# Performance work log

Hardware: AMD Instinct MI355X
Metric: run time of the kernel (lower is better)

Reference implementation:

```python
"""Hybrid latent-token backbone for a diffusion / flow-matching generator (DEPTH interleaved layers).

Inputs:  x (BATCH, SEQ, D_MODEL) noisy latent tokens on a raster grid of width GRID_W,
         c (BATCH, D_MODEL) per-sample conditioning vector,
         ctx (BATCH, CTX_LEN, D_MODEL) context tokens (un-noised prefix of the same trunk),
         c_ctx (D_MODEL,) learned constant conditioning vector for context tokens,
         plus all layer parameters.
Output:  latent stream (BATCH, SEQ, D_MODEL).

Layer i: [half-step SwiGLU] -> [token mixer (i mod 2): 0 = bidirectional HGRN2, 1 = chunked spatial-gating MLP]
         -> [half-step SwiGLU]; every sub-layer is adaLN-modulated and post-normalised with DeepNorm:
         x <- LayerNorm(alpha * x + gate * sublayer(x * (1 + scale) + shift)).
"""
import jax, jax.numpy as jnp
from jax import lax

D_MODEL = 1024
BATCH = 32
SEQ = 2048
DEPTH = 2

GRID_W = 64
CTX_LEN = 256
N_MIXERS = 2
N_HGRN = (DEPTH + N_MIXERS - 1) // N_MIXERS
N_CMLP = DEPTH // N_MIXERS
HG_HEADS = 8
HG_DK = D_MODEL // HG_HEADS
HG_DV = D_MODEL // HG_HEADS
HG_CHUNK = 64
CM_CHUNK = 128
CM_GROUPS = 8
CM_INNER = 3 * D_MODEL
FFN_HIDDEN = ((8 * D_MODEL // 3 + 127) // 128) * 128
DN_ALPHA = (2 * DEPTH) ** 0.25
DN_BETA = (8 * DEPTH) ** -0.25
LN_EPS = 1e-5
RMS_EPS = 1e-6
N_MOD = 9


def layer_norm(x, g, b):
    xf = x.astype(jnp.float32)
    mu = jnp.mean(xf, axis=-1, keepdims=True)
    var = jnp.mean(jnp.square(xf - mu), axis=-1, keepdims=True)
    return ((xf - mu) * lax.rsqrt(var + LN_EPS) * g + b).astype(x.dtype)


def modulation(cond, w_mod, b_mod):
    m = jax.nn.silu(cond) @ w_mod + b_mod
    return m.reshape(m.shape[:-1] + (N_MOD, D_MODEL))


def modulate(x, m, k):
    return x * (1 + m[..., 3 * k + 1, :]) + m[..., 3 * k, :]


def post_norm_update(x, y, m, k, g, b):
    return layer_norm(DN_ALPHA * x + m[..., 3 * k + 2, :] * y, g, b)


def swiglu(h, w_in, w_out):
    gate, up = jnp.split(h @ w_in, 2, axis=-1)
    return (jax.nn.silu(gate) * up) @ w_out


def macaron_half_ffn(x, m, k, w_in, w_out, g, b):
    return post_norm_update(x, 0.5 * swiglu(modulate(x, m, k), w_in, w_out), m, k, g, b)


def gla_chunkwise(q, k, v, logf, s0):
    """Per-channel gated linear recurrence S_t = diag(f_t) S_{t-1} + k_t v_t^T, o_t = S_t^T q_t.
    q, k, logf: (B, H, L, dk); v: (B, H, L, dv); s0: (B, H, dk, dv). Chunkwise form, float32."""
    bsz, nh, length, dk = q.shape
    dv = v.shape[-1]
    n = length // HG_CHUNK

    def blocks(t):
        return t.reshape(bsz, nh, n, HG_CHUNK, t.shape[-1]).transpose(2, 0, 1, 3, 4)

    q, k, v, logf = blocks(q), blocks(k), blocks(v), blocks(logf)
    b = jnp.cumsum(logf, axis=-2)
    b_last = b[..., -1:, :]
    q_in = q * jnp.exp(b)
    k_in = k * jnp.exp(-b)
    k_out = k * jnp.exp(b_last - b)
    lower = jnp.tril(jnp.ones((HG_CHUNK, HG_CHUNK), dtype=bool))
    scores = jnp.where(lower, jnp.einsum('nbhtd,nbhsd->nbhts', q_in, k_in), 0.0)
    o_intra = jnp.einsum('nbhts,nbhse->nbhte', scores, v)
    kv_chunk = jnp.einsum('nbhsd,nbhse->nbhde', k_out, v)
    decay_chunk = jnp.exp(b_last[..., 0, :])

    def step(state, xs):
        q_c, dec_c, kv_c = xs
        o_c = jnp.einsum('bhtd,bhde->bhte', q_c, state)
        return dec_c[..., None] * state + kv_c, o_c

    s_final, o_inter = lax.scan(step, s0, (q_in, decay_chunk, kv_chunk))
    o = (o_intra + o_inter).transpose(1, 2, 0, 3, 4).reshape(bsz, nh, length, dv)
    return o, s_final


def hgrn2_project(h, w_in, lb):
    bsz, length, _ = h.shape
    p = (h @ w_in).astype(jnp.float32)
    p = p.reshape(bsz, length, 5, HG_HEADS, HG_DK).transpose(2, 0, 3, 1, 4)
    q = jax.nn.silu(p[0])
    i = p[1]
    lbb = lb[:, None]
    f = lbb + (1 - lbb) * jax.nn.sigmoid(p[2:4])
    return q, i, 1 - f, jnp.log(f), p[4]


def hgrn2_readout(o, g, norm_w, w_out):
    bsz, nh, length, dv = o.shape
    o = o * lax.rsqrt(jnp.mean(o * o, axis=-1, keepdims=True) + RMS_EPS) * norm_w
    o = o * jax.nn.silu(g)
    return o.transpose(0, 2, 1, 3).reshape(bsz, length, nh * dv).astype(w_out.dtype) @ w_out


def hgrn2_mixer(hx, hc, w_in, lb, norm_w, w_out, ctx_out):
    """Bidirectional HGRN2. Context: own forward + backward scans from zero state.
    Latent: each direction starts from that direction's final context state."""
    qx, ix, kx, lfx, gx = hgrn2_project(hx, w_in, lb)
    qc, ic, kc, lfc, gc = hgrn2_project(hc, w_in, lb)
    s0 = jnp.zeros((hc.shape[0], HG_HEADS, HG_DK, HG_DV), jnp.float32)
    rev = lambda t: jnp.flip(t, axis=2)
    oc_f, sc_f = gla_chunkwise(qc, kc[0], ic, lfc[0], s0)
    oc_b, sc_b = gla_chunkwise(rev(qc), rev(kc[1]), rev(ic), rev(lfc[1]), s0)
    ox_f, _ = gla_chunkwise(qx, kx[0], ix, lfx[0], sc_f)
    ox_b, _ = gla_chunkwise(rev(qx), rev(kx[1]), rev(ix), rev(lfx[1]), sc_b)
    yx = hgrn2_readout(ox_f + rev(ox_b), gx, norm_w, w_out)
    yc = hgrn2_readout(oc_f + rev(oc_b), gc, norm_w, w_out) if ctx_out else None
    return yx, yc


def chunk_mlp(h, n_chunks, w_in, v_g, v_b, w_s, b_s, w_out):
    """gMLP spatial gating inside chunks of CM_CHUNK positions, full (bidirectional) W_s per group.
    h: (B, L, D); w_s: (G, C, C); b_s: (G, C)."""
    bsz, length, _ = h.shape
    u, v = jnp.split(jax.nn.gelu(h @ w_in), 2, axis=-1)
    v = layer_norm(v, v_g, v_b)
    v = v.reshape(bsz, n_chunks, CM_CHUNK, CM_GROUPS, CM_INNER // CM_GROUPS)
    v = jnp.einsum('gts,bnsgc->bntgc', w_s, v) + b_s.T[None, None, :, :, None]
    return (u * v.reshape(bsz, length, CM_INNER)) @ w_out


def setup_inputs(seed: int = 0) -> dict:
    key = jax.random.key(seed)
    ks = jax.random.split(key, 24)
    nrm = lambda k, shape, s: jax.random.normal(k, shape, jnp.float32) * s
    d = D_MODEL
    return {
        "x": nrm(ks[0], (BATCH, SEQ, d), 1.0),
        "c": nrm(ks[1], (BATCH, d), 1.0),
        "ctx": nrm(ks[2], (BATCH, CTX_LEN, d), 1.0),
        "c_ctx": nrm(ks[3], (d,), 1.0),
        "mod_w": nrm(ks[4], (DEPTH, d, N_MOD * d), 0.5 * d ** -0.5),
        "mod_b": nrm(ks[5], (DEPTH, N_MOD * d), 0.02),
        "ln_g": 1.0 + nrm(ks[6], (DEPTH, 3, d), 0.02),
        "ln_b": nrm(ks[7], (DEPTH, 3, d), 0.02),
        "ffn_w_in": nrm(ks[8], (DEPTH, 2, d, 2 * FFN_HIDDEN), d ** -0.5),
        "ffn_w_out": nrm(ks[9], (DEPTH, 2, FFN_HIDDEN, d), DN_BETA * FFN_HIDDEN ** -0.5),
        "hg_w_in": nrm(ks[10], (N_HGRN, d, 5 * d), d ** -0.5),
        "hg_lower_bounds": nrm(ks[11], (2, DEPTH + 1, d), 0.1),
        "hg_norm_w": 1.0 + nrm(ks[12], (N_HGRN, HG_DV), 0.02),
        "hg_w_out": nrm(ks[13], (N_HGRN, d, d), DN_BETA * d ** -0.5),
        "cm_w_in": nrm(ks[14], (N_CMLP, d, 2 * CM_INNER), d ** -0.5),
        "cm_v_g": 1.0 + nrm(ks[15], (N_CMLP, CM_INNER), 0.02),
        "cm_v_b": nrm(ks[16], (N_CMLP, CM_INNER), 0.02),
        "cm_w_s": nrm(ks[17], (N_CMLP, CM_GROUPS, CM_CHUNK, CM_CHUNK), CM_CHUNK ** -0.5),
        "cm_b_s": 1.0 + nrm(ks[18], (N_CMLP, CM_GROUPS, CM_CHUNK), 0.02),
        "cm_w_out": nrm(ks[19], (N_CMLP, CM_INNER, d), DN_BETA * CM_INNER ** -0.5),
    }


def reference(x, c, ctx, c_ctx, mod_w, mod_b, ln_g, ln_b, ffn_w_in, ffn_w_out,
              hg_w_in, hg_lower_bounds, hg_norm_w, hg_w_out,
              cm_w_in, cm_v_g, cm_v_b, cm_w_s, cm_b_s, cm_w_out):
    rows = x.shape[1] // GRID_W
    n_lat_chunks = rows // (CM_CHUNK // GRID_W)
    n_ctx_chunks = ctx.shape[1] // CM_CHUNK
    lb_all = jnp.cumsum(jax.nn.softmax(hg_lower_bounds.astype(jnp.float32), axis=1), axis=1)
    for i in range(DEPTH):
        last = i == DEPTH - 1
        kind = i % N_MIXERS
        j = i // N_MIXERS
        ctx_needed = (not last) or kind == 0
        mx = modulation(c, mod_w[i], mod_b[i])[:, None]
        x = macaron_half_ffn(x, mx, 0, ffn_w_in[i, 0], ffn_w_out[i, 0], ln_g[i, 0], ln_b[i, 0])
        if ctx_needed:
            mc = modulation(c_ctx, mod_w[i], mod_b[i])
            ctx = macaron_half_ffn(ctx, mc, 0, ffn_w_in[i, 0], ffn_w_out[i, 0], ln_g[i, 0], ln_b[i, 0])
        hx = modulate(x, mx, 1)
        if kind == 0:
            lb = lb_all[:, i].reshape(2, HG_HEADS, 1, HG_DK)
            yx, yc = hgrn2_mixer(hx, modulate(ctx, mc, 1), hg_w_in[j], lb, hg_norm_w[j], hg_w_out[j],
                                 ctx_out=not last)
        else:
            yx = chunk_mlp(hx, n_lat_chunks, cm_w_in[j], cm_v_g[j], cm_v_b[j], cm_w_s[j], cm_b_s[j], cm_w_out[j])
            yc = None if last else chunk_mlp(modulate(ctx, mc, 1), n_ctx_chunks, cm_w_in[j], cm_v_g[j],
                                             cm_v_b[j], cm_w_s[j], cm_b_s[j], cm_w_out[j])
        x = post_norm_update(x, yx, mx, 1, ln_g[i, 1], ln_b[i, 1])
        x = macaron_half_ffn(x, mx, 2, ffn_w_in[i, 1], ffn_w_out[i, 1], ln_g[i, 2], ln_b[i, 2])
        if not last:
            ctx = post_norm_update(ctx, yc, mc, 1, ln_g[i, 1], ln_b[i, 1])
            ctx = macaron_half_ffn(ctx, mc, 2, ffn_w_in[i, 1], ffn_w_out[i, 1], ln_g[i, 2], ln_b[i, 2])
    return x
```

## Files before the change

kernel.hip:

```cpp
#include <hip/hip_runtime.h>
#include <hip/hip_cooperative_groups.h>
#include <cstdio>
#include <cstdint>
namespace cg = cooperative_groups;

#define LAS __attribute__((address_space(3)))
typedef unsigned short bf16_t;
typedef short bf16x8 __attribute__((ext_vector_type(8)));
typedef float f32x4 __attribute__((ext_vector_type(4)));
typedef float f32x2 __attribute__((ext_vector_type(2)));
typedef unsigned u32x4 __attribute__((ext_vector_type(4)));
typedef unsigned u32x2 __attribute__((ext_vector_type(2)));

constexpr int D = 1024, NB = 32, SEQ = 2048, CTXL = 256;
constexpr int MX = NB * SEQ;
constexpr int MC = NB * CTXL;
constexpr int MT = MX + MC;
constexpr int FH = 2816, HG5 = 5 * D, CMI = 3072, NMOD = 9;
constexpr float DN_ALPHA = 1.41421356237309515f;
constexpr float LN_EPS = 1e-5f, RMS_EPS = 1e-6f;
constexpr int LDS_BYTES = 149504;
constexpr int NTHREADS = 512;

constexpr size_t WS_MOD = 0;
constexpr size_t WS_LB = WS_MOD + (size_t)2 * 33 * 9216 * 4;
constexpr size_t WS_FIN = WS_LB + 2 * 1024 * 4;
constexpr size_t WS_FOUT = WS_FIN + (size_t)4 * 5632 * 1024 * 2;
constexpr size_t WS_HIN = WS_FOUT + (size_t)4 * 1024 * 2816 * 2;
constexpr size_t WS_HOUT = WS_HIN + (size_t)5120 * 1024 * 2;
constexpr size_t WS_CIN = WS_HOUT + (size_t)1024 * 1024 * 2;
constexpr size_t WS_COUT = WS_CIN + (size_t)6144 * 1024 * 2;
constexpr size_t WS_WSB = WS_COUT + (size_t)1024 * 3072 * 2;
constexpr size_t WS_A0 = WS_WSB + (size_t)8 * 128 * 128 * 2;
constexpr size_t WS_BIG = WS_A0 + (size_t)MT * 1024 * 2;
constexpr size_t WS_END = WS_BIG + (size_t)MX * 6144 * 2;

struct Params {
    const float* in[20];
    float* out;
    unsigned char* ws;
    int ph_lo, ph_hi;
};

__device__ __forceinline__ unsigned cvt_pk_bf16(float lo, float hi) { unsigned r; asm volatile("v_cvt_pk_bf16_f32 %0, %1, %2" : "=v"(r) : "v"(lo), "v"(hi)); return r; }
__device__ __forceinline__ int opaque_tid() { int t = threadIdx.x; asm volatile("" : "+v"(t)); return t; }
__device__ __forceinline__ float bf_lo(unsigned u) { return __uint_as_float(u << 16); }
__device__ __forceinline__ float bf_hi(unsigned u) { return __uint_as_float(u & 0xffff0000u); }
__device__ __forceinline__ float wave_sum(float v) {
#pragma unroll
    for (int o = 1; o < 64; o <<= 1) v += __shfl_xor(v, o);
    return v;
}
__device__ __forceinline__ float sigmoid_f(float x) { return __builtin_amdgcn_rcpf(1.f + __expf(-x)); }
__device__ __forceinline__ float silu_f(float x) { return x * sigmoid_f(x); }
__device__ __forceinline__ float gelu_tanh_f(float x) { const float u = 0.7978845608028654f * (x + 0.044715f * x * x * x); return x * sigmoid_f(2.f * u); }

namespace pg8 {
constexpr int BM = 256, BK = 64, HALF = 128, HTB = HALF * BK * 2, STAGE_BYTES = 8 * HTB, NXCD = 8, WGM = 8;
__host__ __device__ __forceinline__ int lds_byte(int r, int c) { const int st = (r >> 4) * 2 + (c >> 5), rr = r & 15, cc = c & 31, ob = rr * 64 + cc * 2; return st * 1024 + (ob ^ (((ob >> 9) & 1) << 5)); }
__host__ __device__ __forceinline__ void stage_rc(int b, int& R, int& C) { const int st = b / 1024, sb = b % 1024, swz = sb ^ (((sb >> 9) & 1) << 5); R = (st >> 1) * 16 + swz / 64; C = (st & 1) * 32 + (swz % 64) / 2; }
__host__ __device__ __forceinline__ int perm32(int rho) { const int n = rho >> 4, i = rho & 15; return 8 * (i >> 2) + 4 * n + (i & 3); }

struct Unit { int pm, pn; };
struct Gemm { const bf16_t* A; int lda; const bf16_t* Bt; int M, N, K; };

struct StaticOrder {
    int nM, nN, nwg, G, c;
    __device__ void init(int M, int N, int G_, int c_) { nM = M / BM; nN = N / BM; nwg = nM * nN; G = G_; c = c_; }
    __device__ bool next(int i, Unit& u) const {
        const long L = (long)i * G + c; if (L >= nwg) return false;
        int wgid = (int)L; { const int q = nwg / NXCD, r = nwg % NXCD, xcd = wgid % NXCD, off = wgid / NXCD; wgid = (xcd < r ? xcd * (q + 1) : r * (q + 1) + (xcd - r) * q) + off; }
        const int nig = WGM * nN, gid = wgid / nig, fm = gid * WGM, gsz = (nM - fm) < WGM ? (nM - fm) : WGM;
        u.pm = fm + ((wgid % nig) % gsz); u.pn = (wgid % nig) / gsz; return true;
    }
};

template <int MODE> struct Epi {
    bf16_t* O; int ldo; const float* lb;
    __device__ __forceinline__ void operator()(const f32x4 (&acc)[2][2][4][2], const Unit& u, int wr, int wc, int fr, int fq) const {
        const int row0 = u.pm * BM + wr * 64 + fr;
        if constexpr (MODE == 1) {
            const int col0 = u.pn * 128 + wc * 32 + 8 * fq;
#pragma unroll
            for (int ai = 0; ai < 2; ++ai)
#pragma unroll
                for (int m = 0; m < 4; ++m) {
                    const f32x4 g0 = acc[ai][0][m][0], g1 = acc[ai][0][m][1], u0 = acc[ai][1][m][0], u1 = acc[ai][1][m][1];
                    u32x4 o;
                    o.x = cvt_pk_bf16(silu_f(g0[0]) * u0[0], silu_f(g0[1]) * u0[1]);
                    o.y = cvt_pk_bf16(silu_f(g0[2]) * u0[2], silu_f(g0[3]) * u0[3]);
                    o.z = cvt_pk_bf16(silu_f(g1[0]) * u1[0], silu_f(g1[1]) * u1[1]);
                    o.w = cvt_pk_bf16(silu_f(g1[2]) * u1[2], silu_f(g1[3]) * u1[3]);
                    *(u32x4*)(O + (size_t)(row0 + ai * HALF + m * 16) * ldo + col0) = o;
                    __builtin_amdgcn_sched_barrier(0);
                }
        } else {
            const int seg = u.pn >> 2;
#pragma unroll
            for (int bj = 0; bj < 2; ++bj) {
                const int col0 = u.pn * BM + bj * HALF + wc * 32 + 8 * fq;
                f32x4 l0 = {0.f, 0.f, 0.f, 0.f}, l1 = {0.f, 0.f, 0.f, 0.f};
                if (MODE == 2 && (seg == 2 || seg == 3)) { const float* lp = lb + (seg - 2) * 1024 + (col0 & 1023); l0 = *(const f32x4*)lp; l1 = *(const f32x4*)(lp + 4); }
#pragma unroll
                for (int ai = 0; ai < 2; ++ai)
#pragma unroll
                    for (int m = 0; m < 4; ++m) {
                        f32x4 v0 = acc[ai][bj][m][0], v1 = acc[ai][bj][m][1];
                        if constexpr (MODE == 3) {
#pragma unroll
                            for (int i = 0; i < 4; ++i) { v0[i] = gelu_tanh_f(v0[i]); v1[i] = gelu_tanh_f(v1[i]); }
                        }
                        if constexpr (MODE == 2) {
                            if (seg == 0 || seg == 4) {
#pragma unroll
                                for (int i = 0; i < 4; ++i) { v0[i] = silu_f(v0[i]); v1[i] = silu_f(v1[i]); }
                            } else if (seg >= 2) {
#pragma unroll
                                for (int i = 0; i < 4; ++i) {
                                    v0[i] = __logf(l0[i] + (1.f - l0[i]) * sigmoid_f(v0[i]));
                                    v1[i] = __logf(l1[i] + (1.f - l1[i]) * sigmoid_f(v1[i]));
                                }
                            }
                        }
                        u32x4 o;
                        o.x = cvt_pk_bf16(v0[0], v0[1]); o.y = cvt_pk_bf16(v0[2], v0[3]); o.z = cvt_pk_bf16(v1[0], v1[1]); o.w = cvt_pk_bf16(v1[2], v1[3]);
                        *(u32x4*)(O + (size_t)(row0 + ai * HALF + m * 16) * ldo + col0) = o;
                        __builtin_amdgcn_sched_barrier(0);
                    }
            }
        }
    }
};

template <class EpiT>
__device__ __forceinline__ void gemm_phase(LAS unsigned char* lds, const Gemm g, const StaticOrder& S, const EpiT& E) {
    const int tid = opaque_tid(), wid = __builtin_amdgcn_readfirstlane(tid >> 6), lane = tid & 63, wr = wid >> 2, wc = wid & 3, fr = lane & 15, fq = lane >> 4;
    const int K = g.K, nt = K / BK, lda = g.lda;
    unsigned voffA[2], voffB[2];
#pragma unroll
    for (int i = 0; i < 2; ++i) { int R, C; stage_rc(tid * 16 + i * 8192, R, C); const int Rb = (R & ~31) + perm32(R & 31);
        voffA[i] = (unsigned)(R * lda + C) * 2u; voffB[i] = (unsigned)(Rb * K + C) * 2u; }
    const size_t kstep = (size_t)(BK * 2);
    const size_t hstepA = (size_t)HALF * lda * 2, hstepB = (size_t)HALF * K * 2;
    const size_t tstepA = 2 * hstepA, tstepB = 2 * hstepB;
    const unsigned ldsw = (unsigned)wid * 1024u;
    const int aoff = lds_byte(wr * 64 + fr, fq * 8), boff = lds_byte(wc * 32 + fr, fq * 8);
#define PG8_SA(b, h) (((b) * 2 + (h)) * HTB)
#define PG8_SB(b, h) ((4 + (b) * 2 + (h)) * HTB)
#define PG8_STAGE(bufoff, gbase, voff) do { _Pragma("unroll") for (int _i = 0; _i < 2; ++_i) \
        __builtin_amdgcn_global_load_lds((const unsigned*)((const char*)(gbase) + (voff)[_i]), (LAS unsigned*)(lds + (bufoff) + ldsw + _i * 8192), 16, 0, 0); } while (0)
#define PG8_LDA(dst, b, h) do { _Pragma("unroll") for (int m = 0; m < 4; ++m) _Pragma("unroll") for (int k = 0; k < 2; ++k) dst[m][k] = *(const LAS bf16x8*)(lds + PG8_SA(b, h) + aoff + m * 2048 + k * 1024); } while (0)
#define PG8_LDB(dst, b, h) do { _Pragma("unroll") for (int n = 0; n < 2; ++n) _Pragma("unroll") for (int k = 0; k < 2; ++k) dst[n][k] = *(const LAS bf16x8*)(lds + PG8_SB(b, h) + boff + n * 2048 + k * 1024); } while (0)
#define PG8_MMA(ai, bj, At, Bt) do { __builtin_amdgcn_s_setprio(1); _Pragma("unroll") for (int m = 0; m < 4; ++m) _Pragma("unroll") for (int n = 0; n < 2; ++n) _Pragma("unroll") for (int k = 0; k < 2; ++k) \
        acc[ai][bj][m][n] = __builtin_amdgcn_mfma_f32_16x16x32_bf16(Bt[n][k], At[m][k], acc[ai][bj][m][n], 0, 0, 0); __builtin_amdgcn_s_setprio(0); } while (0)
#define PG8_WAIT_V(n) asm volatile("s_waitcnt vmcnt(" #n ")" ::: "memory")
#define PG8_WAIT_L(n) asm volatile("s_waitcnt lgkmcnt(" #n ")" ::: "memory")
#define PG8_BAR __builtin_amdgcn_s_barrier()
#define PG8_SCHED __builtin_amdgcn_sched_barrier(0)
    Unit cur, nxt; int ui = 0;
    if (!S.next(0, cur)) return;
    f32x4 acc[2][2][4][2];
#pragma unroll
    for (int a = 0; a < 2; ++a)
#pragma unroll
        for (int b = 0; b < 2; ++b)
#pragma unroll
            for (int m = 0; m < 4; ++m)
#pragma unroll
                for (int n = 0; n < 2; ++n) acc[a][b][m][n] = (f32x4){0.f, 0.f, 0.f, 0.f};
    bf16x8 At[4][2], B0[2][2], B1[2][2];
    const char* cA = (const char*)g.A + (size_t)cur.pm * tstepA; const char* cB = (const char*)g.Bt + (size_t)cur.pn * tstepB;
    PG8_STAGE(PG8_SB(0, 0), cB, voffB); PG8_STAGE(PG8_SA(0, 0), cA, voffA); PG8_STAGE(PG8_SB(0, 1), cB + hstepB, voffB); PG8_STAGE(PG8_SA(0, 1), cA + hstepA, voffA);
    if (wr == 1) PG8_BAR;
    PG8_WAIT_V(4); PG8_BAR;
    PG8_STAGE(PG8_SB(1, 0), cB + kstep, voffB); PG8_STAGE(PG8_SA(1, 0), cA + kstep, voffA); PG8_STAGE(PG8_SB(1, 1), cB + hstepB + kstep, voffB);
    PG8_WAIT_V(6); PG8_BAR;
    for (;;) {
        const bool has_next = S.next(ui + 1, nxt);
        const char* nA = has_next ? (const char*)g.A + (size_t)nxt.pm * tstepA : cA; const char* nB = has_next ? (const char*)g.Bt + (size_t)nxt.pn * tstepB : cB;
        for (int t = 0; t < nt; t += 2) {
            const bool last = (t == nt - 2);
            const char* a1 = cA + (size_t)(t + 1) * kstep;
            const char* a2 = last ? nA : cA + (size_t)(t + 2) * kstep; const char* b2 = last ? nB : cB + (size_t)(t + 2) * kstep;
            const char* a3 = a2 + kstep; const char* b3 = b2 + kstep;
            PG8_LDB(B0, 0, 0); PG8_SCHED; PG8_LDA(At, 0, 0); PG8_STAGE(PG8_SA(1, 1), a1 + hstepA, voffA);
            PG8_WAIT_L(8); PG8_BAR; PG8_WAIT_L(0); PG8_MMA(0, 0, At, B0); PG8_BAR; PG8_SCHED;
            PG8_LDB(B1, 0, 1); PG8_STAGE(PG8_SB(0, 0), b2, voffB);
            PG8_BAR; PG8_WAIT_L(0); PG8_MMA(0, 1, At, B1); PG8_BAR;
            PG8_LDA(At, 0, 1); PG8_STAGE(PG8_SA(0, 0), a2, voffA);
            PG8_BAR; PG8_WAIT_L(0); PG8_MMA(1, 0, At, B0); PG8_BAR; PG8_SCHED;
            PG8_STAGE(PG8_SB(0, 1), b2 + hstepB, voffB);
            PG8_WAIT_V(6); PG8_BAR; PG8_MMA(1, 1, At, B1); PG8_BAR;
            PG8_LDB(B0, 1, 0); PG8_SCHED; PG8_LDA(At, 1, 0); PG8_STAGE(PG8_SA(0, 1), a2 + hstepA, voffA);
            PG8_WAIT_L(8); PG8_BAR; PG8_WAIT_L(0); PG8_MMA(0, 0, At, B0); PG8_BAR; PG8_SCHED;
            PG8_LDB(B1, 1, 1); PG8_STAGE(PG8_SB(1, 0), b3, voffB);
            PG8_BAR; PG8_WAIT_L(0); PG8_MMA(0, 1, At, B1); PG8_BAR;
            PG8_LDA(At, 1, 1); PG8_STAGE(PG8_SA(1, 0), a3, voffA);
            PG8_BAR; PG8_WAIT_L(0); PG8_MMA(1, 0, At, B0); PG8_BAR; PG8_SCHED;
            PG8_STAGE(PG8_SB(1, 1), b3 + hstepB, voffB);
            PG8_WAIT_V(6); PG8_BAR; PG8_MMA(1, 1, At, B1); PG8_BAR;
        }
        E(acc, cur, wr, wc, fr, fq);
        if (!has_next) break;
#pragma unroll
        for (int a = 0; a < 2; ++a)
#pragma unroll
            for (int b = 0; b < 2; ++b)
#pragma unroll
                for (int m = 0; m < 4; ++m)
#pragma unroll
                    for (int n = 0; n < 2; ++n) acc[a][b][m][n] = (f32x4){0.f, 0.f, 0.f, 0.f};
        cur = nxt; cA = nA; cB = nB; ++ui;
    }
    PG8_WAIT_V(0);
    if (wr == 0) PG8_BAR;
    PG8_BAR;
#undef PG8_SA
#undef PG8_SB
#undef PG8_STAGE
#undef PG8_LDA
#undef PG8_LDB
#undef PG8_MMA
#undef PG8_WAIT_V
#undef PG8_WAIT_L
#undef PG8_BAR
#undef PG8_SCHED
}
}

template <int MODE>
__device__ __forceinline__ void run_gemm(LAS unsigned char* lds, const bf16_t* A, int lda, const bf16_t* Bt, int M, int N, int K, bf16_t* O, int ldo, const float* lb) {
    pg8::Gemm g{A, lda, Bt, M, N, K};
    pg8::StaticOrder S; S.init(M, N, gridDim.x, blockIdx.x);
    pg8::Epi<MODE> E{O, ldo, lb};
    pg8::gemm_phase(lds, g, S, E);
}

__device__ __forceinline__ void p0_mod_item(const Params& p, LAS unsigned char* lds, int item) {
    const int tid = opaque_tid();
    const int layer = item / 144, cgp = item % 144, col0 = cgp * 64;
    const float* c = p.in[1]; const float* cctx = p.in[3];
    const float* W = p.in[4] + (size_t)layer * 1024 * 9216; const float* bias = p.in[5] + (size_t)layer * 9216;
    float* mout = (float*)(p.ws + WS_MOD) + (size_t)layer * 33 * 9216;
    LAS float* S = (LAS float*)lds;
    __syncthreads();
    for (int i = tid; i < 33 * 1024; i += NTHREADS) { const int r = i >> 10, k = i & 1023; const float v = r < 32 ? c[r * 1024 + k] : cctx[k]; S[i] = silu_f(v); }
    __syncthreads();
    const int col = tid & 63, ks = tid >> 6;
    float acc[33];
#pragma unroll
    for (int r = 0; r < 33; ++r) acc[r] = 0.f;
    for (int k4 = 0; k4 < 32; ++k4) {
        const int k = ks * 128 + k4 * 4;
        const float w0 = W[(size_t)(k + 0) * 9216 + col0 + col], w1 = W[(size_t)(k + 1) * 9216 + col0 + col], w2 = W[(size_t)(k + 2) * 9216 + col0 + col], w3 = W[(size_t)(k + 3) * 9216 + col0 + col];
#pragma unroll
        for (int r = 0; r < 33; ++r) { const f32x4 s4 = *(const LAS f32x4*)(S + r * 1024 + k); acc[r] += w0 * s4[0] + w1 * s4[1] + w2 * s4[2] + w3 * s4[3]; }
    }
    __syncthreads();
    LAS float* red = (LAS float*)lds;
#pragma unroll
    for (int r = 0; r < 33; ++r) red[(ks * 33 + r) * 64 + col] = acc[r];
    __syncthreads();
    for (int i = tid; i < 33 * 64; i += NTHREADS) {
        const int r = i >> 6, cc = i & 63; float s = 0.f;
#pragma unroll
        for (int q = 0; q < 8; ++q) s += red[(q * 33 + r) * 64 + cc];
        mout[(size_t)r * 9216 + col0 + cc] = s + bias[col0 + cc];
    }
    __syncthreads();
}

__device__ __forceinline__ void p0_transpose_item(const float* W, int K, int N, bf16_t* WT, int k0, int n0, int drow0, LAS float* scr, int lane) {
#pragma unroll 8
    for (int i = 0; i < 32; ++i) { const int kk = 2 * i + (lane >> 5); scr[kk * 33 + (lane & 31)] = W[(size_t)(k0 + kk) * N + n0 + (lane & 31)]; }
    asm volatile("s_waitcnt lgkmcnt(0)" ::: "memory");
    const int c = lane & 7;
#pragma unroll
    for (int j = 0; j < 4; ++j) { const int n = (lane >> 3) + 8 * j; const LAS float* s = scr + (8 * c) * 33 + n;
        u32x4 o; o.x = cvt_pk_bf16(s[0 * 33], s[1 * 33]); o.y = cvt_pk_bf16(s[2 * 33], s[3 * 33]); o.z = cvt_pk_bf16(s[4 * 33], s[5 * 33]); o.w = cvt_pk_bf16(s[6 * 33], s[7 * 33]);
        *(u32x4*)(WT + (size_t)(drow0 + n) * K + k0 + 8 * c) = o; }
    asm volatile("s_waitcnt lgkmcnt(0)" ::: "memory");
}

__device__ __forceinline__ void phase0(const Params& p, LAS unsigned char* lds) {
    const int tid = opaque_tid(), wid = tid >> 6, lane = tid & 63;
    if (blockIdx.x == gridDim.x - 1) {
        const float* lbp = p.in[11]; float* lbo = (float*)(p.ws + WS_LB);
        for (int i = tid; i < 2048; i += NTHREADS) { const int dir = i >> 10, col = i & 1023;
            const float l0 = lbp[(dir * 3 + 0) * 1024 + col], l1 = lbp[(dir * 3 + 1) * 1024 + col], l2 = lbp[(dir * 3 + 2) * 1024 + col];
            const float mx = fmaxf(l0, fmaxf(l1, l2)); const float e0 = __expf(l0 - mx), e1 = __expf(l1 - mx), e2 = __expf(l2 - mx);
            lbo[i] = e0 / (e0 + e1 + e2); }
    }
    if (blockIdx.x == gridDim.x - 2) {
        const float* wsp = p.in[17]; bf16_t* wsb = (bf16_t*)(p.ws + WS_WSB);
        for (int i = tid; i < 8 * 128 * 128 / 4; i += NTHREADS) { const f32x4 w = *(const f32x4*)(wsp + 4 * i); u32x2 o; o.x = cvt_pk_bf16(w[0], w[1]); o.y = cvt_pk_bf16(w[2], w[3]); *(u32x2*)(wsb + 4 * i) = o; }
    }
    for (int it = blockIdx.x; it < 288; it += gridDim.x) p0_mod_item(p, lds, it);
    __syncthreads();
    LAS float* scr = (LAS float*)lds + wid * (64 * 33);
    const int gw = blockIdx.x * 8 + wid, nw = gridDim.x * 8;
    for (int mi = 0; mi < 12; ++mi) {
        const float* W; bf16_t* WT; int K, N, mode = 0;
        if (mi < 4) { W = p.in[8] + (size_t)mi * 1024 * 5632; WT = (bf16_t*)(p.ws + WS_FIN) + (size_t)mi * 5632 * 1024; K = 1024; N = 5632; mode = 1; }
        else if (mi < 8) { W = p.in[9] + (size_t)(mi - 4) * 2816 * 1024; WT = (bf16_t*)(p.ws + WS_FOUT) + (size_t)(mi - 4) * 1024 * 2816; K = 2816; N = 1024; }
        else if (mi == 8) { W = p.in[10]; WT = (bf16_t*)(p.ws + WS_HIN); K = 1024; N = 5120; }
        else if (mi == 9) { W = p.in[13]; WT = (bf16_t*)(p.ws + WS_HOUT); K = 1024; N = 1024; }
        else if (mi == 10) { W = p.in[14]; WT = (bf16_t*)(p.ws + WS_CIN); K = 1024; N = 6144; }
        else { W = p.in[19]; WT = (bf16_t*)(p.ws + WS_COUT); K = 3072; N = 1024; }
        const int nblk = N / 32, nitems = (K / 64) * nblk;
        for (int it = gw; it < nitems; it += nw) {
            const int kb = it / nblk, nb = it % nblk, n0 = nb * 32;
            int drow0 = n0;
            if (mode == 1) { const int j = n0 < FH ? n0 : n0 - FH; drow0 = 256 * (j >> 7) + (n0 < FH ? 0 : 128) + (j & 127); }
            p0_transpose_item(W, K, N, WT, kb * 64, n0, drow0, scr, lane);
        }
    }
}

struct RowArgs {
    const float* xs_x; const float* xs_c; int nrows;
    const bf16_t* y; float ysc; const float* m; int k; const float* g; const float* b;
    float* xd; bf16_t* hd; const float* m2; int k2;
};
__device__ __forceinline__ void row_phase(const RowArgs& a) {
    const int tid0 = opaque_tid(); const int wid = tid0 >> 6, lane = tid0 & 63;
    for (int row = blockIdx.x * 8 + wid; row < a.nrows; row += gridDim.x * 8) {
        const int mrow = row < MX ? (row >> 11) : 32;
        const float* xr = row < MX ? a.xs_x + (size_t)row * D : a.xs_c + (size_t)(row - MX) * D;
        f32x4 v[4];
#pragma unroll
        for (int j = 0; j < 4; ++j) v[j] = *(const f32x4*)(xr + j * 256 + lane * 4);
        if (a.y) {
            const float* gp = a.m + (size_t)mrow * 9216 + (3 * a.k + 2) * 1024;
            float s = 0.f;
#pragma unroll
            for (int j = 0; j < 4; ++j) {
                const u32x2 yy = *(const u32x2*)(a.y + (size_t)row * D + j * 256 + lane * 4);
                const f32x4 gt = *(const f32x4*)(gp + j * 256 + lane * 4);
                v[j][0] = DN_ALPHA * v[j][0] + gt[0] * a.ysc * bf_lo(yy.x); v[j][1] = DN_ALPHA * v[j][1] + gt[1] * a.ysc * bf_hi(yy.x);
                v[j][2] = DN_ALPHA * v[j][2] + gt[2] * a.ysc * bf_lo(yy.y); v[j][3] = DN_ALPHA * v[j][3] + gt[3] * a.ysc * bf_hi(yy.y);
                s += (v[j][0] + v[j][1]) + (v[j][2] + v[j][3]);
            }
            const float mean = wave_sum(s) * (1.f / D); float s2 = 0.f;
#pragma unroll
            for (int j = 0; j < 4; ++j) { v[j] = v[j] - mean; s2 += (v[j][0] * v[j][0] + v[j][1] * v[j][1]) + (v[j][2] * v[j][2] + v[j][3] * v[j][3]); }
            const float rstd = __builtin_amdgcn_rsqf(wave_sum(s2) * (1.f / D) + LN_EPS);
#pragma unroll
            for (int j = 0; j < 4; ++j) { const f32x4 gg = *(const f32x4*)(a.g + j * 256 + lane * 4), bb = *(const f32x4*)(a.b + j * 256 + lane * 4); v[j] = v[j] * rstd * gg + bb; }
            if (a.xd && row < MX) {
#pragma unroll
                for (int j = 0; j < 4; ++j) *(f32x4*)(a.xd + (size_t)row * D + j * 256 + lane * 4) = v[j];
            }
        }
        if (a.hd) {
            const float* shp = a.m2 + (size_t)mrow * 9216 + (3 * a.k2) * 1024; const float* scp = shp + 1024;
#pragma unroll
            for (int j = 0; j < 4; ++j) {
                const f32x4 sh = *(const f32x4*)(shp + j * 256 + lane * 4), sc = *(const f32x4*)(scp + j * 256 + lane * 4);
                const f32x4 h = v[j] * (sc + 1.f) + sh;
                u32x2 o; o.x = cvt_pk_bf16(h[0], h[1]); o.y = cvt_pk_bf16(h[2], h[3]);
                *(u32x2*)(a.hd + (size_t)row * D + j * 256 + lane * 4) = o;
            }
        }
    }
}

constexpr int GLA_DIRB = 74240;
__device__ __forceinline__ void gla_phase(const Params& p, LAS unsigned char* lds) {
    const int tid = opaque_tid(), dir = tid >> 8, tl = tid & 255, w = tl >> 6, lane = tl & 63, fr = lane & 15, fq = lane >> 4;
    const int cp = lane, qt = w;
    bf16_t* P = (bf16_t*)(p.ws + WS_BIG); bf16_t* R = (bf16_t*)(p.ws + WS_A0);
    const float* normw = p.in[12];
    LAS unsigned char* base = lds + dir * GLA_DIRB;
    LAS bf16_t* Qin = (LAS bf16_t*)base;
    LAS bf16_t* Kin = (LAS bf16_t*)(base + 17408);
    LAS bf16_t* Sc = Kin;
    LAS bf16_t* KinT = (LAS bf16_t*)(base + 34816);
    LAS bf16_t* VT = (LAS bf16_t*)(base + 53248);
    LAS float* tot = (LAS float*)(base + 71680);
    LAS float* dec = (LAS float*)(base + 73728);
    for (int item = blockIdx.x; item < NB * 8; item += gridDim.x) {
        const int b = item >> 3, h = item & 7;
        f32x4 Sacc[8][2];
#pragma unroll
        for (int m = 0; m < 8; ++m) { Sacc[m][0] = (f32x4){0.f, 0.f, 0.f, 0.f}; Sacc[m][1] = (f32x4){0.f, 0.f, 0.f, 0.f}; }
        unsigned rq[16], rv[16], rl[16];
        auto chunk_row = [&](int ci, int t) -> size_t {
            const bool isc = ci < 4; const int lc = isc ? ci : ci - 4, L = isc ? CTXL : SEQ; const int rbase = isc ? MX + b * CTXL : b * SEQ;
            const int tok = dir == 0 ? 64 * lc + t : L - 1 - (64 * lc + t);
            return (size_t)(rbase + tok);
        };
        auto load_chunk = [&](int ci) {
            const bf16_t* rp = P + chunk_row(ci, 16 * qt) * HG5 + h * 128 + 2 * cp;
            const long step = dir == 0 ? (long)HG5 : -(long)HG5;
#pragma unroll
            for (int i = 0; i < 16; ++i) {
                rq[i] = *(const unsigned*)rp; rv[i] = *(const unsigned*)(rp + 1024); rl[i] = *(const unsigned*)(rp + (2 + dir) * 1024);
                rp += step; asm volatile("" : "+v"(rp));
            }
        };
        __syncthreads();
        load_chunk(0);
        for (int ci = 0; ci < 36; ++ci) {
            const bool isc = ci < 4;
            {
                float run0 = 0.f, run1 = 0.f;
#pragma unroll
                for (int i = 0; i < 16; ++i) { run0 += bf_lo(rl[i]); run1 += bf_hi(rl[i]); }
                *(LAS f32x2*)(tot + qt * 128 + 2 * cp) = (f32x2){run0, run1};
#pragma unroll
                for (int hh = 0; hh < 2; ++hh) {
                    u32x4 a, c;
#pragma unroll
                    for (int u = 0; u < 4; ++u) { const int ip = 4 * hh + u;
                        a[u] = (rv[2 * ip] & 0xffffu) | (rv[2 * ip + 1] << 16); c[u] = (rv[2 * ip] >> 16) | (rv[2 * ip + 1] & 0xffff0000u); }
                    *(LAS u32x4*)(VT + (2 * cp) * 72 + 16 * qt + 8 * hh) = a;
                    *(LAS u32x4*)(VT + (2 * cp + 1) * 72 + 16 * qt + 8 * hh) = c;
                }
                __syncthreads();
                float pre0 = 0.f, pre1 = 0.f, all0 = 0.f, all1 = 0.f;
#pragma unroll
                for (int q = 0; q < 4; ++q) { const f32x2 tq = *(const LAS f32x2*)(tot + q * 128 + 2 * cp); if (q < qt) { pre0 += tq[0]; pre1 += tq[1]; } all0 += tq[0]; all1 += tq[1]; }
                if (qt == 0) *(LAS f32x2*)(dec + 2 * cp) = (f32x2){__expf(all0), __expf(all1)};
                float iebp0 = __expf(-pre0), iebp1 = __expf(-pre1);
                float bb0 = pre0, bb1 = pre1;
#pragma unroll
                for (int hh = 0; hh < 2; ++hh) {
                    u32x4 a, c;
#pragma unroll
                    for (int u4 = 0; u4 < 4; ++u4) {
                        float kin0[2], kin1[2];
#pragma unroll
                        for (int u = 0; u < 2; ++u) {
                            const int i = 8 * hh + 2 * u4 + u, t = 16 * qt + i;
                            bb0 += bf_lo(rl[i]); bb1 += bf_hi(rl[i]);
                            const float eb0 = __expf(bb0), eb1 = __expf(bb1), ieb0 = __expf(-bb0), ieb1 = __expf(-bb1);
                            const float k0 = 1.f - eb0 * iebp0, k1 = 1.f - eb1 * iebp1;
                            iebp0 = ieb0; iebp1 = ieb1;
// ... 92 lines not shown
            for (int m = 0; m < 8; ++m) {
#pragma unroll
                for (int ks = 0; ks < 2; ++ks) { const bf16x8 kf = *(const LAS bf16x8*)(KinT + (16 * m + fr) * 72 + 32 * ks + 8 * fq);
#pragma unroll
                    for (int n = 0; n < 2; ++n) Sacc[m][n] = __builtin_amdgcn_mfma_f32_16x16x32_bf16(kf, vfrag[n][ks], Sacc[m][n], 0, 0, 0); }
                const f32x4 dv = *(const LAS f32x4*)(dec + 16 * m + 4 * fq);
                Sacc[m][0] *= dv; Sacc[m][1] *= dv;
            }
            __syncthreads();
        }
        __threadfence(); __syncthreads(); __threadfence();
        {
            const int wid = tid >> 6, lane = tid & 63, sub = lane >> 4, l16 = lane & 15;
            const f32x4 w0 = *(const f32x4*)(normw + 8 * l16), w1 = *(const f32x4*)(normw + 8 * l16 + 4);
#pragma unroll 4
            for (int it = 0; it < 64; ++it) {
                const int t = it * 32 + wid * 4 + sub; const size_t row = (size_t)b * SEQ + t;
                const bf16_t* rp = P + row * HG5 + h * 128 + 8 * l16;
                const u32x4 of = *(const u32x4*)(rp + 2048), ob = *(const u32x4*)(rp + 3072), gg = *(const u32x4*)(rp + 4096);
                float o[8];
                o[0] = bf_lo(of.x) + bf_lo(ob.x); o[1] = bf_hi(of.x) + bf_hi(ob.x); o[2] = bf_lo(of.y) + bf_lo(ob.y); o[3] = bf_hi(of.y) + bf_hi(ob.y);
                o[4] = bf_lo(of.z) + bf_lo(ob.z); o[5] = bf_hi(of.z) + bf_hi(ob.z); o[6] = bf_lo(of.w) + bf_lo(ob.w); o[7] = bf_hi(of.w) + bf_hi(ob.w);
                float ss = 0.f;
#pragma unroll
                for (int i = 0; i < 8; ++i) ss += o[i] * o[i];
                ss += __shfl_xor(ss, 1); ss += __shfl_xor(ss, 2); ss += __shfl_xor(ss, 4); ss += __shfl_xor(ss, 8);
                const float rs = __builtin_amdgcn_rsqf(ss * (1.f / 128.f) + RMS_EPS);
                u32x4 r;
                r.x = cvt_pk_bf16(o[0] * rs * w0[0] * bf_lo(gg.x), o[1] * rs * w0[1] * bf_hi(gg.x));
                r.y = cvt_pk_bf16(o[2] * rs * w0[2] * bf_lo(gg.y), o[3] * rs * w0[3] * bf_hi(gg.y));
                r.z = cvt_pk_bf16(o[4] * rs * w1[0] * bf_lo(gg.z), o[5] * rs * w1[1] * bf_hi(gg.z));
                r.w = cvt_pk_bf16(o[6] * rs * w1[2] * bf_lo(gg.w), o[7] * rs * w1[3] * bf_hi(gg.w));
                *(u32x4*)(R + row * D + h * 128 + 8 * l16) = r;
            }
        }
        __syncthreads();
    }
}

__device__ __forceinline__ void cm_gate_phase(const Params& p, LAS unsigned char* lds) {
    const int tid = opaque_tid(), wid = tid >> 6, lane = tid & 63, fr = lane & 15, fq = lane >> 4;
    bf16_t* UV = (bf16_t*)(p.ws + WS_BIG);
    const float* vg = p.in[15]; const float* vb = p.in[16]; const float* bs = p.in[18];
    const bf16_t* WSB = (const bf16_t*)(p.ws + WS_WSB);
    LAS bf16_t* Wl = (LAS bf16_t*)lds; LAS bf16_t* Vl = (LAS bf16_t*)(lds + 34816); LAS float* st = (LAS float*)(lds + 34816 + 100352); LAS float* bl = st + 256;
    const int c8 = lane < 48 ? lane : 47;
    for (int ch = blockIdx.x; ch < MX / 128; ch += gridDim.x) {
        const size_t row0 = (size_t)ch * 128;
        __syncthreads();
        for (int rr = 0; rr < 8; ++rr) {
            const int r = wid * 16 + 2 * rr; const bf16_t* vp = UV + (row0 + r) * 6144 + 3072;
            u32x4 x[2][6]; float s[2] = {0.f, 0.f};
#pragma unroll
            for (int q = 0; q < 2; ++q)
#pragma unroll
                for (int i = 0; i < 6; ++i) x[q][i] = *(const u32x4*)(vp + (size_t)q * 6144 + (i * 64 + lane) * 8);
#pragma unroll
            for (int q = 0; q < 2; ++q)
#pragma unroll
                for (int i = 0; i < 6; ++i) s[q] += (bf_lo(x[q][i].x) + bf_hi(x[q][i].x)) + (bf_lo(x[q][i].y) + bf_hi(x[q][i].y)) + (bf_lo(x[q][i].z) + bf_hi(x[q][i].z)) + (bf_lo(x[q][i].w) + bf_hi(x[q][i].w));
            float mean[2], s2[2] = {0.f, 0.f};
#pragma unroll
            for (int q = 0; q < 2; ++q) mean[q] = wave_sum(s[q]) * (1.f / 3072.f);
#pragma unroll
            for (int q = 0; q < 2; ++q)
#pragma unroll
                for (int i = 0; i < 6; ++i) { float d;
                    d = bf_lo(x[q][i].x) - mean[q]; s2[q] += d * d; d = bf_hi(x[q][i].x) - mean[q]; s2[q] += d * d; d = bf_lo(x[q][i].y) - mean[q]; s2[q] += d * d; d = bf_hi(x[q][i].y) - mean[q]; s2[q] += d * d;
                    d = bf_lo(x[q][i].z) - mean[q]; s2[q] += d * d; d = bf_hi(x[q][i].z) - mean[q]; s2[q] += d * d; d = bf_lo(x[q][i].w) - mean[q]; s2[q] += d * d; d = bf_hi(x[q][i].w) - mean[q]; s2[q] += d * d; }
#pragma unroll
            for (int q = 0; q < 2; ++q) { const float rstd = __builtin_amdgcn_rsqf(wave_sum(s2[q]) * (1.f / 3072.f) + LN_EPS); if (lane == 0) { st[2 * (r + q)] = mean[q]; st[2 * (r + q) + 1] = rstd; } }
        }
        for (int g = 0; g < 8; ++g) {
            __syncthreads();
#pragma unroll
            for (int i = 0; i < 4; ++i) { const int idx = tid + NTHREADS * i, r = idx >> 4, cc = idx & 15;
                *(LAS u32x4*)(Wl + r * 136 + cc * 8) = *(const u32x4*)(WSB + (size_t)g * 16384 + r * 128 + cc * 8); }
            if (tid < 128) bl[tid] = bs[g * 128 + tid];
            {
                const float* gp = vg + g * 384 + c8 * 8; const float* bp = vb + g * 384 + c8 * 8;
                const f32x4 g0 = *(const f32x4*)gp, g1 = *(const f32x4*)(gp + 4), b0 = *(const f32x4*)bp, b1 = *(const f32x4*)(bp + 4);
                const bf16_t* xp = UV + (row0 + wid) * 6144 + 3072 + g * 384 + c8 * 8;
#pragma unroll
                for (int hb = 0; hb < 2; ++hb) {
                    u32x4 xv[8];
#pragma unroll
                    for (int i = 0; i < 8; ++i) { xv[i] = *(const u32x4*)xp; xp += 8 * 6144; asm volatile("" : "+v"(xp)); }
#pragma unroll
                    for (int i = 0; i < 8; ++i) { const int sr = wid + 8 * (8 * hb + i);
                        const f32x2 ms = *(const LAS f32x2*)(st + 2 * sr); const float mean = ms[0], rstd = ms[1]; const u32x4 x = xv[i];
                        u32x4 o;
                        o.x = cvt_pk_bf16((bf_lo(x.x) - mean) * rstd * g0[0] + b0[0], (bf_hi(x.x) - mean) * rstd * g0[1] + b0[1]);
                        o.y = cvt_pk_bf16((bf_lo(x.y) - mean) * rstd * g0[2] + b0[2], (bf_hi(x.y) - mean) * rstd * g0[3] + b0[3]);
                        o.z = cvt_pk_bf16((bf_lo(x.z) - mean) * rstd * g1[0] + b1[0], (bf_hi(x.z) - mean) * rstd * g1[1] + b1[1]);
                        o.w = cvt_pk_bf16((bf_lo(x.w) - mean) * rstd * g1[2] + b1[2], (bf_hi(x.w) - mean) * rstd * g1[3] + b1[3]);
                        if (lane < 48) *(LAS u32x4*)(Vl + sr * 392 + c8 * 8) = o; }
                }
            }
            __syncthreads();
            u32x2 uu[8][3];
            { const bf16_t* up = UV + (row0 + fr) * 6144 + g * 384 + wid * 48 + 4 * fq;
#pragma unroll
            for (int m = 0; m < 8; ++m) {
#pragma unroll
                for (int n = 0; n < 3; ++n) uu[m][n] = *(const u32x2*)(up + n * 16);
                up += 16 * 6144; asm volatile("" : "+v"(up)); } }
            f32x4 acc[3][8];
#pragma unroll
            for (int n = 0; n < 3; ++n)
#pragma unroll
                for (int m = 0; m < 8; ++m) acc[n][m] = (f32x4){0.f, 0.f, 0.f, 0.f};
#pragma unroll 1
            for (int ks = 0; ks < 4; ++ks) {
                bf16x8 af[3];
#pragma unroll
                for (int n = 0; n < 3; ++n) {
                    const LAS bf16_t* vp = Vl + (32 * ks + 8 * fq) * 392 + wid * 48 + n * 16 + fr;
#pragma unroll
                    for (int i = 0; i < 8; ++i) af[n][i] = (short)vp[i * 392];
                }
#pragma unroll
                for (int m = 0; m < 8; ++m) {
                    const bf16x8 bfrag = *(const LAS bf16x8*)(Wl + (16 * m + fr) * 136 + 32 * ks + 8 * fq);
#pragma unroll
                    for (int n = 0; n < 3; ++n) acc[n][m] = __builtin_amdgcn_mfma_f32_16x16x32_bf16(af[n], bfrag, acc[n][m], 0, 0, 0);
                    if (m & 1) __builtin_amdgcn_sched_barrier(0);
                }
            }
            bf16_t* zp = UV + (row0 + fr) * 6144 + g * 384 + wid * 48 + 4 * fq;
#pragma unroll
            for (int m = 0; m < 8; ++m) {
                const float bias = bl[16 * m + fr];
#pragma unroll
                for (int n = 0; n < 3; ++n) {
                    const u32x2 u2 = uu[m][n];
                    u32x2 o; o.x = cvt_pk_bf16(bf_lo(u2.x) * (acc[n][m][0] + bias), bf_hi(u2.x) * (acc[n][m][1] + bias));
                    o.y = cvt_pk_bf16(bf_lo(u2.y) * (acc[n][m][2] + bias), bf_hi(u2.y) * (acc[n][m][3] + bias));
                    *(u32x2*)(zp + n * 16) = o;
                }
                zp += 16 * 6144; asm volatile("" : "+v"(zp));
            }
        }
    }
}

#ifndef EN_MASK
#define EN_MASK 255
#endif
constexpr int EN = EN_MASK;
__global__ void __launch_bounds__(NTHREADS, 2) fwd_megakernel(Params p) {
    extern __shared__ __attribute__((aligned(16))) unsigned char lds_raw[];
    LAS unsigned char* lds = (LAS unsigned char*)lds_raw;
    cg::grid_group grid = cg::this_grid();
    const float* x_in = p.in[0]; const float* ctx_in = p.in[2];
    const float* mod0 = (const float*)(p.ws + WS_MOD); const float* mod1 = mod0 + (size_t)33 * 9216;
    const float* lbv = (const float*)(p.ws + WS_LB);
    const float* ln_g = p.in[6]; const float* ln_b = p.in[7];
    bf16_t* A0 = (bf16_t*)(p.ws + WS_A0); bf16_t* BIG = (bf16_t*)(p.ws + WS_BIG);
    const bf16_t* FIN = (const bf16_t*)(p.ws + WS_FIN); const bf16_t* FOUT = (const bf16_t*)(p.ws + WS_FOUT);
    const bf16_t* HIN = (const bf16_t*)(p.ws + WS_HIN); const bf16_t* HOUT = (const bf16_t*)(p.ws + WS_HOUT);
    const bf16_t* CIN = (const bf16_t*)(p.ws + WS_CIN); const bf16_t* COUT = (const bf16_t*)(p.ws + WS_COUT);
    const size_t FIN_SZ = (size_t)5632 * 1024, FOUT_SZ = (size_t)1024 * 2816;
    for (int ph = p.ph_lo; ph < p.ph_hi; ++ph) {
        int kind;
        switch (ph) {
        case 0: kind = 0; break;
        case 1: case 4: case 8: case 11: case 14: case 18: case 21: kind = 1; break;
        case 2: case 9: case 12: case 19: kind = 2; break;
        case 3: case 7: case 10: case 13: case 17: case 20: kind = 3; break;
        case 5: kind = 4; break;
        case 6: kind = 5; break;
        case 15: kind = 6; break;
        default: kind = 7; break;
        }
        if (kind == 0) { if (EN & 1) phase0(p, lds); }
        else if (kind == 1) {
            RowArgs a;
            a.xs_x = p.out; a.xs_c = nullptr; a.nrows = MX; a.y = A0; a.ysc = 0.5f; a.xd = p.out; a.hd = A0;
            if (ph == 1) { a.xs_x = x_in; a.xs_c = ctx_in; a.nrows = MT; a.y = nullptr; a.m = mod0; a.k = 0; a.g = ln_g; a.b = ln_b; a.m2 = mod0; a.k2 = 0; }
            else if (ph == 4) { a.xs_x = x_in; a.xs_c = ctx_in; a.nrows = MT; a.m = mod0; a.k = 0; a.g = ln_g + 0 * D; a.b = ln_b + 0 * D; a.m2 = mod0; a.k2 = 1; }
            else if (ph == 8) { a.y = BIG; a.ysc = 1.f; a.m = mod0; a.k = 1; a.g = ln_g + 1 * D; a.b = ln_b + 1 * D; a.m2 = mod0; a.k2 = 2; }
            else if (ph == 11) { a.m = mod0; a.k = 2; a.g = ln_g + 2 * D; a.b = ln_b + 2 * D; a.m2 = mod1; a.k2 = 0; }
            else if (ph == 14) { a.m = mod1; a.k = 0; a.g = ln_g + 3 * D; a.b = ln_b + 3 * D; a.m2 = mod1; a.k2 = 1; }
            else if (ph == 18) { a.ysc = 1.f; a.m = mod1; a.k = 1; a.g = ln_g + 4 * D; a.b = ln_b + 4 * D; a.m2 = mod1; a.k2 = 2; }
            else { a.m = mod1; a.k = 2; a.g = ln_g + 5 * D; a.b = ln_b + 5 * D; a.hd = nullptr; a.m2 = mod1; a.k2 = 0; }
            if (EN & 2) row_phase(a);
        } else if (kind == 2) {
            const int wi = ph == 2 ? 0 : (ph == 9 ? 1 : (ph == 12 ? 2 : 3));
            if (EN & 4) run_gemm<1>(lds, A0, D, FIN + wi * FIN_SZ, ph == 2 ? MT : MX, 2 * FH, D, BIG, FH, nullptr);
        } else if (kind == 3) {
            const bf16_t* A = BIG; int lda = FH, M = MX, K = FH; const bf16_t* Bt; bf16_t* O = A0;
            if (ph == 3) { Bt = FOUT; M = MT; }
            else if (ph == 7) { A = A0; lda = D; K = D; Bt = HOUT; O = BIG; }
            else if (ph == 10) Bt = FOUT + 1 * FOUT_SZ;
            else if (ph == 13) Bt = FOUT + 2 * FOUT_SZ;
            else if (ph == 17) { lda = 2 * CMI; K = CMI; Bt = COUT; }
            else Bt = FOUT + 3 * FOUT_SZ;
            if (EN & 8) run_gemm<0>(lds, A, lda, Bt, M, D, K, O, D, nullptr);
        } else if (kind == 4) { if (EN & 16) run_gemm<2>(lds, A0, D, HIN, MT, HG5, D, BIG, HG5, lbv); }
        else if (kind == 5) { if (EN & 32) gla_phase(p, lds); }
        else if (kind == 6) { if (EN & 64) run_gemm<3>(lds, A0, D, CIN, MX, 2 * CMI, D, BIG, 2 * CMI, nullptr); }
        else { if (EN & 128) cm_gate_phase(p, lds); }
        if (ph + 1 < p.ph_hi) grid.sync();
    }
}

extern "C" void kernel_launch(void* const* d_in, const int* in_sizes, int n_in, void* d_out, int out_size, void* d_ws, size_t ws_size, hipStream_t stream) {
    static int grid_blocks = 0;
    if (grid_blocks == 0) {
        if (n_in != 20 || out_size != MX * D || ws_size < WS_END) { fprintf(stderr, "kernel_launch: unexpected shapes (n_in %d out %d ws %zu need %zu)\n", n_in, out_size, ws_size, (size_t)WS_END); grid_blocks = -1; return; }
        int dev = 0, cus = 0, per_cu = 0;
        hipGetDevice(&dev);
        hipDeviceGetAttribute(&cus, hipDeviceAttributeMultiprocessorCount, dev);
        if (hipFuncSetAttribute((const void*)fwd_megakernel, hipFuncAttributeMaxDynamicSharedMemorySize, LDS_BYTES) != hipSuccess) { fprintf(stderr, "kernel_launch: hipFuncSetAttribute failed\n"); grid_blocks = -1; return; }
        if (hipOccupancyMaxActiveBlocksPerMultiprocessor(&per_cu, (const void*)fwd_megakernel, NTHREADS, LDS_BYTES) != hipSuccess || per_cu < 1) { fprintf(stderr, "kernel_launch: occupancy query says %d\n", per_cu); per_cu = 1; }
        (void)hipGetLastError();
        grid_blocks = cus * 1;
    }
    if (grid_blocks < 0) return;
    Params p{};
    for (int i = 0; i < 20; ++i) p.in[i] = (const float*)d_in[i];
    p.out = (float*)d_out; p.ws = (unsigned char*)d_ws; p.ph_lo = 0; p.ph_hi = 22;
    void* args[] = {&p};
    hipError_t e = hipLaunchCooperativeKernel((const void*)fwd_megakernel, dim3(grid_blocks), dim3(NTHREADS), args, LDS_BYTES, stream);
    if (e != hipSuccess) fprintf(stderr, "cooperative launch failed: %s (grid %d)\n", hipGetErrorString(e), grid_blocks);
}
```

Measured before the change: 9.602 ms.

## Replace cooperative grid.sync with hierarchical per-XCD atomic barrier

Adds a two-level software grid barrier. Blocks first count arrivals per XCD (read from the hardware register), and one leader per XCD then joins a top-level counter. This barrier replaces cooperative-groups grid.sync for every phase boundary after phase 0, aiming to cut barrier latency and cross-die atomic traffic. It adds spin-with-timeout logic and workspace counters that block 0 zeroes in phase 0. Correctness depends on the fences and on the lazy discovery of per-XCD block counts.

```diff
diff --git a/kernel.hip b/kernel.hip
--- a/kernel.hip
+++ b/kernel.hip
@@ -24,7 +24,8 @@
 
 constexpr size_t WS_MOD = 0;
 constexpr size_t WS_LB = WS_MOD + (size_t)2 * 33 * 9216 * 4;
-constexpr size_t WS_FIN = WS_LB + 2 * 1024 * 4;
+constexpr size_t WS_BAR = WS_LB + 2 * 1024 * 4;
+constexpr size_t WS_FIN = WS_BAR + 4096 * 4;
 constexpr size_t WS_FOUT = WS_FIN + (size_t)4 * 5632 * 1024 * 2;
 constexpr size_t WS_HIN = WS_FOUT + (size_t)4 * 1024 * 2816 * 2;
 constexpr size_t WS_HOUT = WS_HIN + (size_t)5120 * 1024 * 2;
@@ -236,6 +237,68 @@
     pg8::gemm_phase(lds, g, S, E);
 }
 
+#define XB_TMO      128
+#define XB_XCNT(j)  (256  + 64 * (j))
+#define XB_XSUB(j)  (1280 + 64 * (j))
+#define XB_XGEN(j)  (2304 + 64 * (j))
+#define XB_TOP      3328
+#define XB_TOPGEN   3392
+#define XCD_BAR_WORDS 3456
+#define XB_SPIN_CAP (1u << 22)
+__device__ __forceinline__ unsigned xb_ld(unsigned* p)              { return __hip_atomic_load(p, __ATOMIC_RELAXED, __HIP_MEMORY_SCOPE_AGENT); }
+__device__ __forceinline__ unsigned xb_add(unsigned* p, unsigned v) { return __hip_atomic_fetch_add(p, v, __ATOMIC_RELAXED, __HIP_MEMORY_SCOPE_AGENT); }
+__device__ __forceinline__ unsigned xb_xcc_id() { return (unsigned)__builtin_amdgcn_s_getreg((3 << 11) | 20) & 0xFu; }
+#define XB_SPIN(cond, bar) do { unsigned _sp = 0; while (cond) { __builtin_amdgcn_s_sleep(1); \
+    if ((++_sp & 255u) == 0u) { if (xb_ld(&(bar)[XB_TMO])) break; if (_sp > XB_SPIN_CAP) { atomicAdd(&(bar)[XB_TMO], 1u); break; } } } } while (0)
+struct XcdBarrier { unsigned* bar; unsigned x; volatile LAS unsigned* st; };
+__device__ __forceinline__ XcdBarrier xcd_barrier_post(unsigned* bar, volatile LAS unsigned* st) {
+    XcdBarrier b; b.bar = bar; b.x = xb_xcc_id(); b.st = st;
+    if (threadIdx.x == 0) (void)xb_add(&bar[XB_XCNT(b.x)], 1u);
+    return b;
+}
+__device__ __forceinline__ void xcd_barrier_complete(unsigned* bar, unsigned x, unsigned& nloc, unsigned& nx) {
+    const unsigned G = gridDim.x * gridDim.y * gridDim.z;
+    unsigned sum, cnt, mine, sp = 0u;
+    for (;;) {
+        sum = 0u; cnt = 0u; mine = 0u;
+#pragma unroll
+        for (unsigned j = 0; j < 16; ++j) { const unsigned c = xb_ld(&bar[XB_XCNT(j)]); sum += c; cnt += (c > 0u) ? 1u : 0u; mine = (j == x) ? c : mine; }
+        if (sum == G) break;
+        __builtin_amdgcn_s_sleep(1);
+        if ((++sp & 255u) == 0u) { if (xb_ld(&bar[XB_TMO])) break; if (sp > XB_SPIN_CAP) { atomicAdd(&bar[XB_TMO], 1u); break; } }
+    }
+    nloc = mine > 0u ? mine : 1u; nx = cnt > 0u ? cnt : 1u;
+}
+__device__ __forceinline__ void xcd_barrier(const XcdBarrier& b) {
+    asm volatile("s_waitcnt vmcnt(0)" ::: "memory");
+    __syncthreads();
+    if (threadIdx.x == 0) {
+        unsigned* bar = b.bar;
+        __builtin_amdgcn_s_waitcnt(0);
+        unsigned nloc = b.st[0], nx = b.st[1];
+        if (nloc == 0u) { xcd_barrier_complete(bar, b.x, nloc, nx); b.st[0] = nloc; b.st[1] = nx; }
+        const unsigned old = xb_add(&bar[XB_XSUB(b.x)], 1u);
+        const unsigned gen = old / nloc;
+        if (old + 1u == (gen + 1u) * nloc) {
+            __builtin_amdgcn_fence(__ATOMIC_RELEASE, "agent");
+            asm volatile("s_waitcnt vmcnt(0)" ::: "memory");
+            const unsigned og = xb_add(&bar[XB_TOP], 1u);
+            const unsigned tg = og / nx;
+            if (og + 1u == (tg + 1u) * nx) xb_add(&bar[XB_TOPGEN], 1u);
+            else XB_SPIN(xb_ld(&bar[XB_TOPGEN]) == tg, bar);
+            __builtin_amdgcn_fence(__ATOMIC_ACQUIRE, "agent");
+            xb_add(&bar[XB_XGEN(b.x)], 1u);
+            asm volatile("s_waitcnt vmcnt(0)" ::: "memory");
+        } else {
+            XB_SPIN(xb_ld(&bar[XB_XGEN(b.x)]) == gen, bar);
+            __builtin_amdgcn_fence(__ATOMIC_ACQUIRE, "agent");
+            asm volatile("s_waitcnt vmcnt(0)" ::: "memory");
+        }
+    }
+    __syncthreads();
+}
+
+
 __device__ __forceinline__ void p0_mod_item(const Params& p, LAS unsigned char* lds, int item) {
     const int tid = opaque_tid();
     const int layer = item / 144, cgp = item % 144, col0 = cgp * 64;
@@ -284,6 +347,7 @@
 
 __device__ __forceinline__ void phase0(const Params& p, LAS unsigned char* lds) {
     const int tid = opaque_tid(), wid = tid >> 6, lane = tid & 63;
+    if (blockIdx.x == 0) { unsigned* bar = (unsigned*)(p.ws + WS_BAR); for (int i = tid; i < 4096; i += NTHREADS) bar[i] = 0u; }
     if (blockIdx.x == gridDim.x - 1) {
         const float* lbp = p.in[11]; float* lbo = (float*)(p.ws + WS_LB);
         for (int i = tid; i < 2048; i += NTHREADS) { const int dir = i >> 10, col = i & 1023;
@@ -682,6 +746,9 @@
     extern __shared__ __attribute__((aligned(16))) unsigned char lds_raw[];
     LAS unsigned char* lds = (LAS unsigned char*)lds_raw;
     cg::grid_group grid = cg::this_grid();
+    volatile LAS unsigned* xst = (volatile LAS unsigned*)(lds + LDS_BYTES - 16);
+    if (threadIdx.x == 0) { xst[0] = 0u; xst[1] = 0u; }
+    XcdBarrier xb; xb.bar = (unsigned*)(p.ws + WS_BAR); xb.x = 0; xb.st = xst;
     const float* x_in = p.in[0]; const float* ctx_in = p.in[2];
     const float* mod0 = (const float*)(p.ws + WS_MOD); const float* mod1 = mod0 + (size_t)33 * 9216;
     const float* lbv = (const float*)(p.ws + WS_LB);
@@ -731,7 +798,10 @@
         else if (kind == 5) { if (EN & 32) gla_phase(p, lds); }
         else if (kind == 6) { if (EN & 64) run_gemm<3>(lds, A0, D, CIN, MX, 2 * CMI, D, BIG, 2 * CMI, nullptr); }
         else { if (EN & 128) cm_gate_phase(p, lds); }
-        if (ph + 1 < p.ph_hi) grid.sync();
+        if (ph + 1 < p.ph_hi) {
+            if (ph == 0) { grid.sync(); xb = xcd_barrier_post((unsigned*)(p.ws + WS_BAR), xst); }
+            else xcd_barrier(xb);
+        }
     }
 }
 
```

Result: faster. 9.348 ms (-2.6%).
